# Optimization experiments

Hardware: AMD Instinct MI355X
Metric: run time of the kernel (lower is better)

Reference implementation:

```python
"""Hybrid diffusion / flow-matching backbone block over latent tokens (2 trunk layers).

Inputs:
  x     (BATCH, SEQ, D_MODEL)      noisy latent tokens on a grid of width GRID_W (row = t // GRID_W, col = t % GRID_W)
  c     (BATCH, D_MODEL)           per-sample conditioning vector (timestep + pooled condition)
  ctx   (BATCH, CTX_LEN, D_MODEL)  context tokens, processed as an un-noised prefix by the same layer weights
  c_ctx (D_MODEL,)                 learned constant conditioning vector used for the context tokens
  plus all layer parameters.
Output:
  (BATCH, SEQ, D_MODEL) latent stream after the final RMSNorm.

Layer pattern: even layers = [GQA (qk-RMSNorm, 2-D axial rotary) || 2-D neighbourhood attention]
as parallel head groups of one combined input projection and one output projection; odd layers =
Fourier (2-D DFT, real part) token mixing over 4 channel groups + linear map. Every layer ends with a
gated ConvFFN (depthwise width-3 conv between up-projection and SiLU gate). adaLN shift/scale/gate
modulate every sub-layer; RMSNorm pre-norm; plain residual adds.
"""
import jax, jax.numpy as jnp
from jax import lax

D_MODEL = 1024
BATCH = 4
SEQ = 4096
DEPTH = 2

GRID_W = 64
CTX_LEN = 256
HEAD_DIM_A = 128
HEADS_A = D_MODEL // (2 * HEAD_DIM_A)
KV_HEADS_A = HEADS_A // 2
GROUP_A = HEADS_A // KV_HEADS_A
HEAD_DIM_B = 64
HEADS_B = D_MODEL // (2 * HEAD_DIM_B)
NA_MAX_ROWS = 8
NA_WIN_COLS = 16
Q_BLOCK = 128
FOURIER_GROUPS = 4
D_FF = 2816
CONV_W = 3
ROPE_THETA = 10000.0
ROPE_PAIRS_AXIS = HEAD_DIM_A // 4
EPS = 1e-6
QA_COLS = HEADS_A * HEAD_DIM_A
KA_COLS = KV_HEADS_A * HEAD_DIM_A
B_COLS = HEADS_B * HEAD_DIM_B
Q_COLS = QA_COLS + B_COLS
IN_COLS = Q_COLS + 2 * KA_COLS + 2 * B_COLS
MIX_WIDTH = QA_COLS + B_COLS


def rmsnorm(x, g):
    xf = x.astype(jnp.float32)
    y = xf * lax.rsqrt(jnp.mean(xf * xf, axis=-1, keepdims=True) + EPS)
    return (y * g.astype(jnp.float32)).astype(x.dtype)


def adaln(vec, w, b):
    m = jax.nn.silu(vec) @ w + b
    return jnp.split(m[..., None, :], 6, axis=-1)


def modulate(h, shift, scale):
    return h * (1.0 + scale) + shift


def heads(t, n):
    return t.reshape(*t.shape[:-1], n, -1)


def axial_rope(length):
    t = jnp.arange(length)
    row = (t // GRID_W).astype(jnp.float32)
    col = (t % GRID_W).astype(jnp.float32)
    freqs = ROPE_THETA ** (-jnp.arange(ROPE_PAIRS_AXIS, dtype=jnp.float32) / ROPE_PAIRS_AXIS)
    ang = jnp.concatenate([row[:, None] * freqs, col[:, None] * freqs], axis=-1)
    return jnp.cos(ang)[:, None, :], jnp.sin(ang)[:, None, :]


def apply_rope(x, cos, sin):
    xf = x.astype(jnp.float32).reshape(*x.shape[:-1], -1, 2)
    x0, x1 = xf[..., 0], xf[..., 1]
    out = jnp.stack([x0 * cos - x1 * sin, x0 * sin + x1 * cos], axis=-1)
    return out.reshape(x.shape).astype(x.dtype)


def attend(q, k, v):
    s = jnp.einsum('bqkgd,bskd->bkgqs', q, k).astype(jnp.float32)
    p = jax.nn.softmax(s, axis=-1).astype(v.dtype)
    o = jnp.einsum('bkgqs,bskd->bqkgd', p, v)
    return o.reshape(*o.shape[:2], -1)


def gqa_blocks(q, k, v):
    bn, length = q.shape[:2]
    nb = length // Q_BLOCK
    qb = q.reshape(bn, nb, Q_BLOCK, KV_HEADS_A, GROUP_A, HEAD_DIM_A).transpose(1, 0, 2, 3, 4, 5)
    o = lax.map(lambda qi: attend(qi, k, v), qb)
    return o.transpose(1, 0, 2, 3).reshape(bn, length, -1)


def neighbourhood_attention(q, k, v, ck, cv, rpb):
    bn, length, nh, hd = q.shape
    rows = length // GRID_W
    wr = min(NA_MAX_ROWS, rows)
    grid = lambda t: t.reshape(bn, rows, GRID_W, nh, hd)
    kg, vg = grid(k), grid(v)
    r = jnp.arange(rows)
    col = jnp.arange(GRID_W)
    row_start = jnp.clip(r - wr // 2, 0, rows - wr)
    col_idx = (jnp.clip(col - NA_WIN_COLS // 2, 0, GRID_W - NA_WIN_COLS)[:, None]
               + jnp.arange(NA_WIN_COLS))
    row_off = row_start[:, None] + jnp.arange(wr) - r[:, None] + NA_MAX_ROWS - 1
    col_off = col_idx - col[:, None] + NA_WIN_COLS - 1
    n_win = wr * NA_WIN_COLS

    def row_block(args):
        q_r, r0, off_r = args
        kw = lax.dynamic_slice_in_dim(kg, r0, wr, axis=1)[:, :, col_idx]
        vw = lax.dynamic_slice_in_dim(vg, r0, wr, axis=1)[:, :, col_idx]
        bias = rpb[:, off_r][:, :, col_off].transpose(0, 2, 1, 3)
        s_win = jnp.einsum('bchd,bicjhd->bhcij', q_r, kw).astype(jnp.float32) + bias.astype(jnp.float32)
        s_ctx = jnp.einsum('bchd,bshd->bhcs', q_r, ck).astype(jnp.float32)
        s = jnp.concatenate([s_win.reshape(bn, nh, GRID_W, n_win), s_ctx], axis=-1)
        p = jax.nn.softmax(s, axis=-1).astype(v.dtype)
        p_win = p[..., :n_win].reshape(bn, nh, GRID_W, wr, NA_WIN_COLS)
        o = (jnp.einsum('bhcij,bicjhd->bchd', p_win, vw)
             + jnp.einsum('bhcs,bshd->bchd', p[..., n_win:], cv))
        return o.reshape(bn, GRID_W, nh * hd)

    o = lax.map(row_block, (grid(q).transpose(1, 0, 2, 3, 4), row_start, row_off))
    return o.transpose(1, 0, 2, 3).reshape(bn, length, nh * hd)


def attention_mixer(h, hc, w_in, w_out, q_g, k_g, rpb, ctx_out):
    bn, length, _ = h.shape
    kv_splits = [KA_COLS, 2 * KA_COLS, 2 * KA_COLS + B_COLS]
    qa, qb, ka, va, kb, vb = jnp.split(h @ w_in, [QA_COLS, Q_COLS] + [Q_COLS + s for s in kv_splits], axis=-1)
    cka, cva, ckb, cvb = jnp.split(hc @ w_in[:, Q_COLS:], kv_splits, axis=-1)
    scale_a = HEAD_DIM_A ** -0.5
    scale_b = HEAD_DIM_B ** -0.5
    cos, sin = axial_rope(length)
    qa = apply_rope(rmsnorm(heads(qa, HEADS_A), q_g), cos, sin) * scale_a
    ka = apply_rope(rmsnorm(heads(ka, KV_HEADS_A), k_g), cos, sin)
    cka = rmsnorm(heads(cka, KV_HEADS_A), k_g)
    cva = heads(cva, KV_HEADS_A)
    oa = gqa_blocks(qa, jnp.concatenate([ka, cka], axis=1),
                    jnp.concatenate([heads(va, KV_HEADS_A), cva], axis=1))
    ckb = heads(ckb, HEADS_B)
    cvb = heads(cvb, HEADS_B)
    ob = neighbourhood_attention(heads(qb, HEADS_B) * scale_b, heads(kb, HEADS_B), heads(vb, HEADS_B),
                                 ckb, cvb, rpb)
    y = jnp.concatenate([oa, ob], axis=-1) @ w_out
    if not ctx_out:
        return y, None
    cq = hc @ w_in[:, :Q_COLS]
    cqa, cqb = jnp.split(cq, [QA_COLS], axis=-1)
    cqa = (rmsnorm(heads(cqa, HEADS_A), q_g) * scale_a).reshape(*hc.shape[:2], KV_HEADS_A, GROUP_A, HEAD_DIM_A)
    coa = attend(cqa, cka, cva)
    cqb = (heads(cqb, HEADS_B) * scale_b)[:, :, :, None, :]
    cob = attend(cqb.reshape(*hc.shape[:2], HEADS_B, 1, HEAD_DIM_B), ckb, cvb)
    yc = jnp.concatenate([coa, cob], axis=-1) @ w_out
    return y, yc


def fourier_mixer(h, w_out):
    bn, length, d = h.shape
    hg = h.astype(jnp.float32).reshape(bn, length, FOURIER_GROUPS, d // FOURIER_GROUPS)
    y = jnp.fft.fft2(hg, axes=(1, 3), norm='ortho').real
    return y.reshape(bn, length, d).astype(h.dtype) @ w_out


def conv_ffn(h, w_up, conv_w, conv_b, w_down):
    u = h @ w_up
    up = jnp.pad(u, ((0, 0), (1, 1), (0, 0)))
    u = up[:, :-2] * conv_w[0] + up[:, 1:-1] * conv_w[1] + up[:, 2:] * conv_w[2] + conv_b
    g, val = jnp.split(u, 2, axis=-1)
    return (jax.nn.silu(g) * val) @ w_down


def setup_inputs(seed: int = 0) -> dict:
    key = jax.random.key(seed)
    ks = jax.random.split(key, 20)
    n_even = (DEPTH + 1) // 2
    n_odd = DEPTH // 2
    nrm = lambda k, shape, s: jax.random.normal(k, shape, jnp.float32) * s
    return {
        "x": nrm(ks[0], (BATCH, SEQ, D_MODEL), 1.0),
        "c": nrm(ks[1], (BATCH, D_MODEL), 1.0),
        "ctx": nrm(ks[2], (BATCH, CTX_LEN, D_MODEL), 1.0),
        "c_ctx": nrm(ks[3], (D_MODEL,), 1.0),
        "mod_w": nrm(ks[4], (DEPTH, D_MODEL, 6 * D_MODEL), 0.5 * D_MODEL ** -0.5),
        "mod_b": nrm(ks[5], (DEPTH, 6 * D_MODEL), 0.02),
        "norm1_g": 1.0 + nrm(ks[6], (DEPTH, D_MODEL), 0.02),
        "norm2_g": 1.0 + nrm(ks[7], (DEPTH, D_MODEL), 0.02),
        "attn_w_in": nrm(ks[8], (n_even, D_MODEL, IN_COLS), D_MODEL ** -0.5),
        "attn_w_out": nrm(ks[9], (n_even, MIX_WIDTH, D_MODEL), MIX_WIDTH ** -0.5),
        "q_norm_g": 1.0 + nrm(ks[10], (n_even, HEAD_DIM_A), 0.02),
        "k_norm_g": 1.0 + nrm(ks[11], (n_even, HEAD_DIM_A), 0.02),
        "na_rpb": nrm(ks[12], (n_even, HEADS_B, 2 * NA_MAX_ROWS - 1, 2 * NA_WIN_COLS - 1), 0.1),
        "fourier_w_out": nrm(ks[13], (n_odd, D_MODEL, D_MODEL), D_MODEL ** -0.5),
        "ffn_w_up": nrm(ks[14], (DEPTH, D_MODEL, 2 * D_FF), D_MODEL ** -0.5),
        "ffn_conv_w": nrm(ks[15], (DEPTH, CONV_W, 2 * D_FF), CONV_W ** -0.5),
        "ffn_conv_b": nrm(ks[16], (DEPTH, 2 * D_FF), 0.02),
        "ffn_w_down": nrm(ks[17], (DEPTH, D_FF, D_MODEL), D_FF ** -0.5),
        "final_g": 1.0 + nrm(ks[18], (D_MODEL,), 0.02),
    }


def reference(x, c, ctx, c_ctx, mod_w, mod_b, norm1_g, norm2_g, attn_w_in, attn_w_out, q_norm_g,
              k_norm_g, na_rpb, fourier_w_out, ffn_w_up, ffn_conv_w, ffn_conv_b, ffn_w_down, final_g):
    for i in range(DEPTH):
        ctx_live = any(j % 2 == 0 for j in range(i + 1, DEPTH))
        sh1, sc1, g1, sh2, sc2, g2 = adaln(c, mod_w[i], mod_b[i])
        h = modulate(rmsnorm(x, norm1_g[i]), sh1, sc1)
        need_hc = (i % 2 == 0) or ctx_live
        if need_hc:
            csh1, csc1, cg1, csh2, csc2, cg2 = adaln(c_ctx, mod_w[i], mod_b[i])
            hc = modulate(rmsnorm(ctx, norm1_g[i]), csh1, csc1)
        if i % 2 == 0:
            e = i // 2
            y, yc = attention_mixer(h, hc, attn_w_in[e], attn_w_out[e], q_norm_g[e], k_norm_g[e],
                                    na_rpb[e], ctx_live)
        else:
            y = fourier_mixer(h, fourier_w_out[i // 2])
            yc = fourier_mixer(hc, fourier_w_out[i // 2]) if ctx_live else None
        x = x + g1 * y
        x = x + g2 * conv_ffn(modulate(rmsnorm(x, norm2_g[i]), sh2, sc2),
                              ffn_w_up[i], ffn_conv_w[i], ffn_conv_b[i], ffn_w_down[i])
        if ctx_live:
            ctx = ctx + cg1 * yc
            ctx = ctx + cg2 * conv_ffn(modulate(rmsnorm(ctx, norm2_g[i]), csh2, csc2),
                                       ffn_w_up[i], ffn_conv_w[i], ffn_conv_b[i], ffn_w_down[i])
    return rmsnorm(x, final_g)
```

## Files before the change

kernel.hip:

```cpp
#include <hip/hip_runtime.h>
#include <hip/hip_cooperative_groups.h>
#include <cstdio>
#include <cstdint>
namespace cg = cooperative_groups;

#define LAS __attribute__((address_space(3)))
typedef unsigned short bf16_t;
typedef short bf16x8 __attribute__((ext_vector_type(8)));
typedef short s16x4 __attribute__((ext_vector_type(4)));
typedef short v4i16_t __attribute__((ext_vector_type(4)));
typedef float f32x4 __attribute__((ext_vector_type(4)));
typedef float f32x8 __attribute__((ext_vector_type(8)));
typedef float f32x16 __attribute__((ext_vector_type(16)));
typedef unsigned u32x4 __attribute__((ext_vector_type(4)));
typedef unsigned u32x2 __attribute__((ext_vector_type(2)));

#ifndef SECMASK
#define SECMASK 0xFFFF
#endif
#define SEC(k) ((SECMASK >> (k)) & 1)
#ifndef MK_SPLIT
#define MK_SPLIT 0
#endif

constexpr int NB = 4, LSEQ = 4096, CTXL = 256, LT = LSEQ + CTXL, MQ = NB * LT, ML = NB * LSEQ, DM = 1024, NIN = 2560, FF = 2816, NUP = 5632;
constexpr int NCH = 2, CHROWS = ML / NCH;
constexpr float EPS = 1e-6f;

constexpr size_t WS_WIN = 0;
constexpr size_t WS_WO = WS_WIN + (size_t)NIN * DM * 2;
constexpr size_t WS_WF = WS_WO + (size_t)DM * DM * 2;
constexpr size_t WS_WUP = WS_WF + (size_t)DM * DM * 2;
constexpr size_t WS_WDN = WS_WUP + 2 * (size_t)NUP * DM * 2;
constexpr size_t WS_DFTC = WS_WDN + 2 * (size_t)DM * FF * 2;
constexpr size_t WS_F1 = WS_DFTC + 512 * 256 * 2;
constexpr size_t WS_F2 = WS_F1 + 128 * 128 * 2;
constexpr size_t WS_TW = WS_F2 + 64 * 128 * 2;
constexpr size_t WS_ROPE = WS_TW + 4096 * 8;
constexpr size_t WS_BAR = WS_ROPE + 64 * 32 * 8;
constexpr size_t WS_MOD = WS_BAR + 16384;
constexpr size_t WS_H = WS_MOD + 2 * 5 * 6144 * 4 + (512 << 10);
constexpr size_t WS_R0 = WS_H + (size_t)MQ * DM * 2 + (512 << 10);
constexpr size_t WS_QKV = WS_R0, WS_MIX = WS_QKV + (size_t)MQ * NIN * 2;
constexpr size_t WS_U = WS_R0, WS_ACT = WS_U + (size_t)CHROWS * NUP * 2;
constexpr size_t WS_Z = WS_R0, WS_A1 = WS_Z + (size_t)ML * 2048 * 2, WS_Y = WS_A1 + (size_t)ML * 2048 * 2;
constexpr size_t WS_END0 = WS_ACT + (size_t)ML * FF * 2, WS_END1 = WS_Y + (size_t)ML * DM * 2, WS_END2 = WS_MIX + (size_t)ML * DM * 2;
constexpr size_t WS_END = WS_END0 > WS_END1 ? (WS_END0 > WS_END2 ? WS_END0 : WS_END2) : (WS_END1 > WS_END2 ? WS_END1 : WS_END2);
static_assert(WS_END <= 268435456ull, "workspace map exceeds 256 MiB");
static_assert(WS_H % 256 == 0 && WS_R0 % 256 == 0 && WS_MOD % 256 == 0, "alignment");

constexpr int LDS_BYTES = 147456;

__device__ __forceinline__ unsigned f2bf(float f) { unsigned u = __float_as_uint(f); return (u + 0x7fffu + ((u >> 16) & 1u)) >> 16; }
__device__ __forceinline__ unsigned pk2(float lo, float hi) { return f2bf(lo) | (f2bf(hi) << 16); }
__device__ __forceinline__ float bf2f(unsigned v) { return __uint_as_float(v << 16); }
__device__ __forceinline__ unsigned cvt_pk_bf16(float lo, float hi) { unsigned r; asm volatile("v_cvt_pk_bf16_f32 %0, %1, %2" : "=v"(r) : "v"(lo), "v"(hi)); return r; }
__device__ __forceinline__ float wave_sum(float v) {
#pragma unroll
    for (int o = 1; o < 64; o <<= 1) v += __shfl_xor(v, o);
    return v;
}

namespace pg8 {
constexpr int BM = 256, BK = 64, HALF = 128, HTB = HALF * BK * 2, STAGE_BYTES = 8 * HTB, NXCD = 8, WGM = 8;
__host__ __device__ __forceinline__ int lds_byte(int r, int c) { const int st = (r >> 4) * 2 + (c >> 5), rr = r & 15, cc = c & 31, ob = rr * 64 + cc * 2; return st * 1024 + (ob ^ (((ob >> 9) & 1) << 5)); }
__host__ __device__ __forceinline__ void stage_rc(int b, int& R, int& C) { const int st = b / 1024, sb = b % 1024, swz = sb ^ (((sb >> 9) & 1) << 5); R = (st >> 1) * 16 + swz / 64; C = (st & 1) * 32 + (swz % 64) / 2; }
__host__ __device__ __forceinline__ int perm32(int rho) { const int n = rho >> 4, i = rho & 15; return 8 * (i >> 2) + 4 * n + (i & 3); }

struct Unit { int pm, pn; };
struct Gemm { const bf16_t* A; const bf16_t* Bt; int lda, ldb, K, gs; };

struct StaticOrder {
    int nM, nN, nwg, G, c;
    __host__ __device__ void init(int M, int N, int G_, int c_) { nM = M / BM; nN = N / BM; nwg = nM * nN; G = G_; c = c_; }
    __host__ __device__ bool next(int i, Unit& u) const {
        const long L = (long)i * G + c; if (L >= nwg) return false;
        int wgid = (int)L; { const int q = nwg / NXCD, r = nwg % NXCD, xcd = wgid % NXCD, off = wgid / NXCD; wgid = (xcd < r ? xcd * (q + 1) : r * (q + 1) + (xcd - r) * q) + off; }
        const int nig = WGM * nN, gid = wgid / nig, fm = gid * WGM, gsz = (nM - fm) < WGM ? (nM - fm) : WGM;
        u.pm = fm + ((wgid % nig) % gsz); u.pn = (wgid % nig) / gsz; return true;
    }
};

struct EpiStore {
    static constexpr bool PERM = true;
    bf16_t* O; int ldc;
    __device__ __forceinline__ void operator()(const f32x4 (&acc)[2][2][4][2], const Unit& u, int wr, int wc, int fr, int fq) const {
        const int row0 = u.pm * BM + wr * 64 + fr, col0 = u.pn * BM + wc * 32 + 8 * fq;
#pragma unroll
        for (int ai = 0; ai < 2; ++ai)
#pragma unroll
            for (int m = 0; m < 4; ++m) { bf16_t* rowp = O + (size_t)(row0 + ai * HALF + m * 16) * ldc + col0;
#pragma unroll
                for (int bj = 0; bj < 2; ++bj) { const f32x4 v0 = acc[ai][bj][m][0], v1 = acc[ai][bj][m][1];
                    u32x4 w; w.x = cvt_pk_bf16(v0[0], v0[1]); w.y = cvt_pk_bf16(v0[2], v0[3]); w.z = cvt_pk_bf16(v1[0], v1[1]); w.w = cvt_pk_bf16(v1[2], v1[3]);
                    *(u32x4*)(rowp + bj * HALF) = w; } }
    }
};
struct EpiResid {
    static constexpr bool PERM = true;
    const float* R; float* O; const float* gate;
    __device__ __forceinline__ void operator()(const f32x4 (&acc)[2][2][4][2], const Unit& u, int wr, int wc, int fr, int fq) const {
        const int row0 = u.pm * BM + wr * 64 + fr, col0 = u.pn * BM + wc * 32 + 8 * fq;
        const float* gp = gate + (size_t)((u.pm * BM) >> 12) * 6144 + col0;
        f32x4 gv[2][2];
#pragma unroll
        for (int bj = 0; bj < 2; ++bj)
#pragma unroll
            for (int n = 0; n < 2; ++n) gv[bj][n] = *(const f32x4*)(gp + bj * HALF + 4 * n);
#pragma unroll
        for (int ai = 0; ai < 2; ++ai)
#pragma unroll
            for (int m = 0; m < 4; ++m) { const size_t ro = (size_t)(row0 + ai * HALF + m * 16) * DM + col0;
#pragma unroll
                for (int bj = 0; bj < 2; ++bj)
#pragma unroll
                    for (int n = 0; n < 2; ++n) { const size_t idx = ro + bj * HALF + 4 * n;
                        const f32x4 r = *(const f32x4*)(R + idx);
                        *(f32x4*)(O + idx) = r + gv[bj][n] * acc[ai][bj][m][n]; } }
    }
};

template <class Epi>
__device__ __forceinline__ void gemm_phase(LAS unsigned char* lds, const Gemm g, const StaticOrder& S, const Epi& E) {
    const int tid = threadIdx.x, wid = __builtin_amdgcn_readfirstlane(tid >> 6), lane = tid & 63, wr = wid >> 2, wc = wid & 3, fr = lane & 15, fq = lane >> 4;
    const int K = g.K, nt = K / BK;
    unsigned voffA[2], voffB[2];
#pragma unroll
    for (int i = 0; i < 2; ++i) { int R, C; stage_rc(tid * 16 + i * 8192, R, C); const int Rb = Epi::PERM ? ((R & ~31) + perm32(R & 31)) : R;
        voffA[i] = (unsigned)(R * g.lda + C) * 2u; voffB[i] = (unsigned)(Rb * g.ldb + C) * 2u; }
    const size_t kstep = (size_t)(BK * 2);
    const size_t hstepA = (size_t)HALF * g.lda * 2, hstepB = (size_t)HALF * g.ldb * 2;
    const unsigned ldsw = (unsigned)wid * 1024u;
    const int aoff = lds_byte(wr * 64 + fr, fq * 8), boff = lds_byte(wc * 32 + fr, fq * 8);
    const int gmask = (1 << g.gs) - 1;
#define PG8_APTR(u) ((const char*)g.A + (size_t)(u).pm * 2 * hstepA + (size_t)((u).pn >> g.gs) * (size_t)K * 2)
#define PG8_BPTR(u) ((const char*)g.Bt + (size_t)((u).pn & gmask) * 2 * hstepB)
#define PG8_SA(b, h) (((b) * 2 + (h)) * HTB)
#define PG8_SB(b, h) ((4 + (b) * 2 + (h)) * HTB)
#define PG8_STAGE(bufoff, gbase, voff) do { _Pragma("unroll") for (int _i = 0; _i < 2; ++_i) \
        __builtin_amdgcn_global_load_lds((const unsigned*)((const char*)(gbase) + (voff)[_i]), (LAS unsigned*)(lds + (bufoff) + ldsw + _i * 8192), 16, 0, 0); } while (0)
#define PG8_LDA(dst, b, h) do { _Pragma("unroll") for (int m = 0; m < 4; ++m) _Pragma("unroll") for (int k = 0; k < 2; ++k) dst[m][k] = *(const LAS bf16x8*)(lds + PG8_SA(b, h) + aoff + m * 2048 + k * 1024); } while (0)
#define PG8_LDB(dst, b, h) do { _Pragma("unroll") for (int n = 0; n < 2; ++n) _Pragma("unroll") for (int k = 0; k < 2; ++k) dst[n][k] = *(const LAS bf16x8*)(lds + PG8_SB(b, h) + boff + n * 2048 + k * 1024); } while (0)
#define PG8_MMA(ai, bj, At, Bt) do { __builtin_amdgcn_s_setprio(1); _Pragma("unroll") for (int m = 0; m < 4; ++m) _Pragma("unroll") for (int n = 0; n < 2; ++n) _Pragma("unroll") for (int k = 0; k < 2; ++k) \
        acc[ai][bj][m][n] = __builtin_amdgcn_mfma_f32_16x16x32_bf16(Bt[n][k], At[m][k], acc[ai][bj][m][n], 0, 0, 0); __builtin_amdgcn_s_setprio(0); } while (0)
#define PG8_WAIT_V(n) asm volatile("s_waitcnt vmcnt(" #n ")" ::: "memory")
#define PG8_WAIT_L(n) asm volatile("s_waitcnt lgkmcnt(" #n ")" ::: "memory")
#define PG8_BAR __builtin_amdgcn_s_barrier()
#define PG8_SCHED __builtin_amdgcn_sched_barrier(0)
    Unit cur, nxt; int ui = 0;
    if (!S.next(0, cur)) return;
    f32x4 acc[2][2][4][2];
#pragma unroll
    for (int a = 0; a < 2; ++a)
#pragma unroll
        for (int b = 0; b < 2; ++b)
#pragma unroll
            for (int m = 0; m < 4; ++m)
#pragma unroll
                for (int n = 0; n < 2; ++n) acc[a][b][m][n] = (f32x4){0.f, 0.f, 0.f, 0.f};
    bf16x8 At[4][2], B0[2][2], B1[2][2];
    const char* cA = PG8_APTR(cur); const char* cB = PG8_BPTR(cur);
    PG8_STAGE(PG8_SB(0, 0), cB, voffB); PG8_STAGE(PG8_SB(0, 1), cB + hstepB, voffB); PG8_STAGE(PG8_SA(0, 0), cA, voffA); PG8_STAGE(PG8_SA(0, 1), cA + hstepA, voffA);
    if (wr == 1) PG8_BAR;
    PG8_WAIT_V(2); PG8_BAR;
    PG8_STAGE(PG8_SB(1, 0), cB + kstep, voffB); PG8_STAGE(PG8_SA(1, 0), cA + kstep, voffA); PG8_STAGE(PG8_SB(1, 1), cB + hstepB + kstep, voffB);
    PG8_WAIT_V(6); PG8_BAR;
    for (;;) {
        const bool has_next = S.next(ui + 1, nxt);
        const char* nA = has_next ? PG8_APTR(nxt) : cA; const char* nB = has_next ? PG8_BPTR(nxt) : cB;
        for (int t = 0; t < nt; t += 2) {
            const bool last = (t == nt - 2);
            const char* a1 = cA + (size_t)(t + 1) * kstep;
            const char* a2 = last ? nA : cA + (size_t)(t + 2) * kstep; const char* b2 = last ? nB : cB + (size_t)(t + 2) * kstep;
            const char* a3 = a2 + kstep; const char* b3 = b2 + kstep;
            PG8_LDB(B0, 0, 0); PG8_LDB(B1, 0, 1); PG8_SCHED; PG8_LDA(At, 0, 0); PG8_STAGE(PG8_SA(1, 1), a1 + hstepA, voffA);
            PG8_WAIT_V(8); PG8_WAIT_L(0); PG8_BAR; PG8_MMA(0, 0, At, B0); PG8_MMA(0, 1, At, B1); PG8_BAR; PG8_SCHED;
            PG8_LDA(At, 0, 1); PG8_STAGE(PG8_SB(0, 0), b2, voffB); PG8_STAGE(PG8_SB(0, 1), b2 + hstepB, voffB); PG8_STAGE(PG8_SA(0, 0), a2, voffA);
            PG8_WAIT_V(8); PG8_WAIT_L(0); PG8_BAR; PG8_MMA(1, 0, At, B0); PG8_MMA(1, 1, At, B1); PG8_BAR; PG8_SCHED;
            PG8_LDB(B0, 1, 0); PG8_LDB(B1, 1, 1); PG8_SCHED; PG8_LDA(At, 1, 0); PG8_STAGE(PG8_SA(0, 1), a2 + hstepA, voffA);
            PG8_WAIT_V(8); PG8_WAIT_L(0); PG8_BAR; PG8_MMA(0, 0, At, B0); PG8_MMA(0, 1, At, B1); PG8_BAR; PG8_SCHED;
            PG8_LDA(At, 1, 1); PG8_STAGE(PG8_SB(1, 0), b3, voffB); PG8_STAGE(PG8_SB(1, 1), b3 + hstepB, voffB); PG8_STAGE(PG8_SA(1, 0), a3, voffA);
            PG8_WAIT_V(8); PG8_WAIT_L(0); PG8_BAR; PG8_MMA(1, 0, At, B0); PG8_MMA(1, 1, At, B1); PG8_BAR; PG8_SCHED;
        }
        if (wr == 0) PG8_BAR;
        E(acc, cur, wr, wc, fr, fq);
        if (!has_next) break;
#pragma unroll
        for (int a = 0; a < 2; ++a)
#pragma unroll
            for (int b = 0; b < 2; ++b)
#pragma unroll
                for (int m = 0; m < 4; ++m)
#pragma unroll
                    for (int n = 0; n < 2; ++n) acc[a][b][m][n] = (f32x4){0.f, 0.f, 0.f, 0.f};
        cur = nxt; cA = nA; cB = nB; ++ui;
        if (wr == 1) PG8_BAR;
    }
    PG8_WAIT_V(0);
    PG8_BAR;
#undef PG8_APTR
#undef PG8_BPTR
#undef PG8_SA
#undef PG8_SB
#undef PG8_STAGE
#undef PG8_LDA
#undef PG8_LDB
#undef PG8_MMA
#undef PG8_WAIT_V
#undef PG8_WAIT_L
#undef PG8_BAR
#undef PG8_SCHED
}
}

namespace att {
constexpr int D = 128, NW = 8, QBLK = 32, KVBLK = 64;
constexpr float SCALE = 0.088388347648318440f;
constexpr float THR = 8.f;
constexpr int LDQ = NIN, LDK = NIN, LDO = DM;
constexpr size_t SHM_V = KVBLK * D * 2, SHM_K = KVBLK * D * 2, SHM_ATTN = 2 * SHM_V + 2 * SHM_K + NW * 64 * 4;
#define KSWZ(row, colB) ((row) * 256 + ((colB) ^ (((row) & 7) << 4)))
#define SBAR() __builtin_amdgcn_sched_barrier(0)
__device__ __forceinline__ int crow(int r, int hi) { return (r & 3) + 8 * (r >> 2) + 4 * hi; }
__device__ __forceinline__ unsigned cvtpk(float lo, float hi) { unsigned r; asm volatile("v_cvt_pk_bf16_f32 %0, %1, %2" : "=v"(r) : "v"(lo), "v"(hi)); return r; }

__device__ __forceinline__ void partialSM(f32x16& p0, f32x16& p1, float& m_reg, float& mn, float& alpha) {
  constexpr float C = SCALE * 1.4426950408889634f;
  float pmax = p0[0];
#pragma unroll
  for (int r = 1; r < 16; ++r) pmax = fmaxf(pmax, p0[r]);
#pragma unroll
  for (int r = 0; r < 16; ++r) pmax = fmaxf(pmax, p1[r]);
  { auto rr = __builtin_amdgcn_permlane32_swap(__float_as_uint(pmax), __float_as_uint(pmax), false, false);
    pmax = fmaxf(__uint_as_float(rr[0]), __uint_as_float(rr[1])); }
  if (__builtin_expect(__all(pmax - m_reg <= THR / SCALE), 1)) { mn = m_reg; alpha = 1.f; }
  else { mn = fmaxf(m_reg, pmax); alpha = __builtin_amdgcn_exp2f((m_reg - mn) * C); m_reg = mn; }
  float mnC = -mn * C;
#pragma unroll
  for (int r = 0; r < 16; ++r) p0[r] = fmaf(p0[r], C, mnC);
#pragma unroll
  for (int r = 0; r < 16; ++r) p1[r] = fmaf(p1[r], C, mnC);
#pragma unroll
  for (int r = 0; r < 16; ++r) p0[r] = __builtin_amdgcn_exp2f(p0[r]);
}
__device__ __forceinline__ void finishSM(f32x16& p0, f32x16& p1, float alpha, float& l_reg, bf16x8& pa0, bf16x8& pa1, bf16x8& pa2, bf16x8& pa3) {
#pragma unroll
  for (int r = 0; r < 16; ++r) p1[r] = __builtin_amdgcn_exp2f(p1[r]);
  float ps = 0;
#pragma unroll
  for (int r = 0; r < 16; ++r) ps += p0[r];
#pragma unroll
  for (int r = 0; r < 16; ++r) ps += p1[r];
  { auto rr = __builtin_amdgcn_permlane32_swap(__float_as_uint(ps), __float_as_uint(ps), false, false);
    ps = __uint_as_float(rr[0]) + __uint_as_float(rr[1]); }
  l_reg = l_reg * alpha + ps;
#define PK4(P, BASE, OUT) do { unsigned a0 = cvtpk(P[BASE + 0], P[BASE + 1]), a1 = cvtpk(P[BASE + 2], P[BASE + 3]);   \
    unsigned b0 = cvtpk(P[BASE + 4], P[BASE + 5]), b1 = cvtpk(P[BASE + 6], P[BASE + 7]);                              \
    auto r0 = __builtin_amdgcn_permlane32_swap(a0, b0, false, false); auto r1 = __builtin_amdgcn_permlane32_swap(a1, b1, false, false); \
    u32x4 w = {r0[0], r1[0], r0[1], r1[1]}; OUT = *reinterpret_cast<bf16x8*>(&w); } while (0)
  PK4(p0, 0, pa0); PK4(p0, 8, pa1); PK4(p1, 0, pa2); PK4(p1, 8, pa3);
#undef PK4
}
__device__ __forceinline__ void qkt(f32x16& p0, f32x16& p1, const bf16_t* Ks, const bf16x8* qr, int r32, int hi) {
  p0 = f32x16{}; p1 = f32x16{};
#pragma unroll
  for (int d0 = 0; d0 < 8; ++d0) { int cb = (d0 * 16 + hi * 8) * 2;
    bf16x8 b0 = *reinterpret_cast<const bf16x8*>((const char*)Ks + KSWZ(r32, cb));
    bf16x8 b1 = *reinterpret_cast<const bf16x8*>((const char*)Ks + KSWZ(32 + r32, cb));
// ... 395 lines not shown
            for (int e = 0; e < 8; ++e) { wg[j][e] = cw[j * NUP + c + e]; wv[j][e] = cw[j * NUP + FF + c + e]; }
#pragma unroll
        for (int e = 0; e < 8; ++e) { bg[e] = cb[c + e]; bv[e] = cb[FF + c + e]; }
        float pg[8], pv[8], cg_[8], cv_[8], ng[8], nv[8];
        auto ld = [&](int t, float* g8, float* v8) {
            if (t < 0 || t >= CHROWS || ((t >> 12) != (t0 >> 12))) {
#pragma unroll
                for (int e = 0; e < 8; ++e) { g8[e] = 0.f; v8[e] = 0.f; }
            } else {
                const u32x4 a = *(const u32x4*)(U + (size_t)t * NUP + np), bq = *(const u32x4*)(U + (size_t)t * NUP + np + 128);
#pragma unroll
                for (int e = 0; e < 4; ++e) { g8[2 * e] = bf2f(a[e] & 0xffffu); g8[2 * e + 1] = bf2f(a[e] >> 16); v8[2 * e] = bf2f(bq[e] & 0xffffu); v8[2 * e + 1] = bf2f(bq[e] >> 16); }
            }
        };
        ld(t0 - 1, pg, pv); ld(t0, cg_, cv_);
#pragma unroll
        for (int i = 0; i < RCH; ++i) {
            ld(t0 + i + 1, ng, nv);
            float y[8];
#pragma unroll
            for (int e = 0; e < 8; ++e) {
                const float gg = pg[e] * wg[0][e] + cg_[e] * wg[1][e] + ng[e] * wg[2][e] + bg[e];
                const float vv = pv[e] * wv[0][e] + cv_[e] * wv[1][e] + nv[e] * wv[2][e] + bv[e];
                y[e] = gg / (1.f + __expf(-gg)) * vv;
            }
            u32x4 w; w.x = pk2(y[0], y[1]); w.y = pk2(y[2], y[3]); w.z = pk2(y[4], y[5]); w.w = pk2(y[6], y[7]);
            *(u32x4*)(ACT + ((size_t)chunk * CHROWS + t0 + i) * FF + c) = w;
#pragma unroll
            for (int e = 0; e < 8; ++e) { pg[e] = cg_[e]; pv[e] = cv_[e]; cg_[e] = ng[e]; cv_[e] = nv[e]; }
        }
    }
}

template <int STAGE>
__device__ __forceinline__ void fft_phase(const bf16_t* __restrict__ IN, bf16_t* __restrict__ OUT, const bf16_t* __restrict__ F, const float2* __restrict__ TW, LAS unsigned char* lds, int G, int bx) {
    constexpr int MB = STAGE == 1 ? 8 : 4, PITCH = 528;
    const int tid = threadIdx.x, wid = __builtin_amdgcn_readfirstlane(tid >> 6), lane = tid & 63, n = lane & 15, kq = lane >> 4;
    for (int it = bx; it < 1024; it += G) {
        const int g = it & 3, t = (it >> 2) & 63, b = it >> 8;
#pragma unroll
        for (int i = 0; i < 8; ++i) { const int cid = tid + 512 * i, row = cid >> 5, cc = cid & 31, ri = row >> 6, tt = row & 63;
            const size_t srow = STAGE == 1 ? ((size_t)b * 4096 + tt * 64 + t) : (((size_t)b * 64 + t) * 64 + tt);
            const u32x4 v = *(const u32x4*)(IN + srow * 2048 + g * 512 + ri * 256 + cc * 8);
            *(LAS u32x4*)(lds + row * PITCH + cc * 16) = v; }
        __syncthreads();
        f32x4 acc[MB][2];
#pragma unroll
        for (int mb = 0; mb < MB; ++mb) { acc[mb][0] = (f32x4){0.f, 0.f, 0.f, 0.f}; acc[mb][1] = (f32x4){0.f, 0.f, 0.f, 0.f}; }
#pragma unroll 1
        for (int ks = 0; ks < 4; ++ks) {
            bf16x8 bfr[2];
#pragma unroll
            for (int j = 0; j < 2; ++j) { const int nb = 2 * wid + j;
                const LAS unsigned char* p = lds + (ks * 32 + 8 * kq + (n >> 2)) * PITCH + (nb * 16 + 4 * (n & 3)) * 2;
                const s16x4 lo = vtr(p), hi = vtr(p + 4 * PITCH);
                bfr[j] = (bf16x8){lo[0], lo[1], lo[2], lo[3], hi[0], hi[1], hi[2], hi[3]}; }
#pragma unroll
            for (int mb = 0; mb < MB; ++mb) { const bf16x8 afr = *(const bf16x8*)(F + (mb * 16 + n) * 128 + ks * 32 + 8 * kq);
                acc[mb][0] = __builtin_amdgcn_mfma_f32_16x16x32_bf16(afr, bfr[0], acc[mb][0], 0, 0, 0);
                acc[mb][1] = __builtin_amdgcn_mfma_f32_16x16x32_bf16(afr, bfr[1], acc[mb][1], 0, 0, 0); }
        }
        if constexpr (STAGE == 1) {
#pragma unroll
            for (int mb = 0; mb < 4; ++mb)
#pragma unroll
                for (int jj = 0; jj < 4; ++jj) { const int k1 = mb * 16 + 4 * kq + jj; const float2 cs = TW[k1 * t];
                    bf16_t* orow = OUT + (((size_t)b * 64 + k1) * 64 + t) * 2048 + g * 512;
#pragma unroll
                    for (int j = 0; j < 2; ++j) { const float re = acc[mb][j][jj], im = acc[mb + 4][j][jj]; const int col = (2 * wid + j) * 16 + n;
                        orow[col] = (bf16_t)f2bf(re * cs.x + im * cs.y); orow[256 + col] = (bf16_t)f2bf(im * cs.x - re * cs.y); } }
        } else {
#pragma unroll
            for (int mb = 0; mb < 4; ++mb)
#pragma unroll
                for (int jj = 0; jj < 4; ++jj) { const int k2 = mb * 16 + 4 * kq + jj;
                    bf16_t* orow = OUT + ((size_t)b * 4096 + t + 64 * k2) * 1024 + g * 256;
#pragma unroll
                    for (int j = 0; j < 2; ++j) orow[(2 * wid + j) * 16 + n] = (bf16_t)f2bf(acc[mb][j][jj] * (1.f / 1024.f)); }
        }
        __syncthreads();
    }
}

#define FFN_CHUNK(l, ch) \
    if (RUN) { pg8::Gemm g{H + (size_t)(ch) * CHROWS * DM, (const bf16_t*)(ws + WS_WUP) + (size_t)(l) * NUP * DM, DM, DM, DM, 30}; pg8::StaticOrder S; S.init(CHROWS, NUP, G, bx); pg8::EpiStore E{U, NUP}; if (SEC(2)) pg8::gemm_phase(lds, g, S, E); } \
    SEAM(); \
    if (SEC(8) && RUN) convgate_phase(U, ACT, a.in[I_CW] + (size_t)(l) * 3 * NUP, a.in[I_CB] + (size_t)(l) * NUP, ch, G, bx); \
    SEAM();
#define FFN_LAYER(l) \
    if (SEC(1) && RUN) norm_mod_phase(a.out, nullptr, false, a.in[I_N2G] + (l) * DM, MOD + (size_t)(l) * 5 * 6144, 3, H, G, bx); \
    SEAM(); \
    FFN_CHUNK(l, 0) FFN_CHUNK(l, 1) \
    if (RUN) { pg8::Gemm g{ACT, (const bf16_t*)(ws + WS_WDN) + (size_t)(l) * DM * FF, FF, FF, FF, 30}; pg8::StaticOrder S; S.init(ML, DM, G, bx); pg8::EpiResid E{a.out, a.out, MOD + (size_t)(l) * 5 * 6144 + 5 * 1024}; if (SEC(6)) pg8::gemm_phase(lds, g, S, E); } \
    SEAM();
static_assert(NCH == 2, "FFN_LAYER expands two chunks");
constexpr int NPH = 10 + 4 * NCH + 10;
__global__ void __launch_bounds__(512, 2) fwd_kernel(Args a) {
    extern __shared__ __attribute__((aligned(16))) unsigned char lds_g[];
    LAS unsigned char* lds = (LAS unsigned char*)lds_g;
    const int G = gridDim.x, bx = blockIdx.x;
    const int vcu = (G % 8 == 0) ? (bx % 8) * (G / 8) + bx / 8 : bx;
    unsigned char* ws = a.ws;
    bf16_t* H = (bf16_t*)(ws + WS_H); bf16_t* QKV = (bf16_t*)(ws + WS_QKV); bf16_t* MIX = (bf16_t*)(ws + WS_MIX);
    bf16_t* U = (bf16_t*)(ws + WS_U); bf16_t* ACT = (bf16_t*)(ws + WS_ACT);
    bf16_t* Z = (bf16_t*)(ws + WS_Z); bf16_t* A1 = (bf16_t*)(ws + WS_A1); bf16_t* Y = (bf16_t*)(ws + WS_Y);
    float* MOD = (float*)(ws + WS_MOD);
    const int lo = a.ph_lo, hi = a.ph_hi;
    int ph = 0;
    volatile LAS unsigned* xst = (volatile LAS unsigned*)(lds + LDS_BYTES - 16);
    if (threadIdx.x == 0) { xst[0] = 0u; xst[1] = 0u; }
    __syncthreads();
    const XcdBarrier xbar = xcd_barrier_post((unsigned*)(ws + WS_BAR), xst);
    if (hi < 0) cg::this_grid().sync();
#if MK_SPLIT
#define SEAM() do { ++ph; } while (0)
#else
#define SEAM() do { if (lo <= ph && ph + 1 < hi) xcd_barrier(xbar); ++ph; } while (0)
#endif
#define RUN (lo <= ph && ph < hi)


    if (SEC(0) && RUN) p0_prologue(a, lds, G, bx);
    SEAM();
    if (SEC(1) && RUN) norm_mod_phase(a.in[I_X], a.in[I_CTX], true, a.in[I_N1G], MOD, 0, H, G, bx);
    SEAM();
    if (RUN) { pg8::Gemm g{H, (const bf16_t*)(ws + WS_WIN), DM, DM, DM, 30}; pg8::StaticOrder S; S.init(MQ, NIN, G, bx); pg8::EpiStore E{QKV, NIN}; if (SEC(2)) pg8::gemm_phase(lds, g, S, E); }
    SEAM();
    if (SEC(3) && RUN) qknorm_phase(QKV, a.in[I_QG], a.in[I_KG], (const float2*)(ws + WS_ROPE), G, bx);
    SEAM();
    if ((SEC(4) || SEC(5)) && RUN) attention_phase(QKV, a.in[I_RPB], MIX, lds_g, lds, G, vcu);
    SEAM();
    if (RUN) { pg8::Gemm g{MIX, (const bf16_t*)(ws + WS_WO), DM, DM, DM, 30}; pg8::StaticOrder S; S.init(ML, DM, G, bx); pg8::EpiResid E{a.in[I_X], a.out, MOD + 2048}; if (SEC(6)) pg8::gemm_phase(lds, g, S, E); }
    SEAM();
    FFN_LAYER(0);
    if (SEC(1) && RUN) norm_mod_phase(a.out, nullptr, false, a.in[I_N1G] + DM, MOD + 5 * 6144, 0, H, G, bx);
    SEAM();
    if (RUN) { pg8::Gemm g{H, (const bf16_t*)(ws + WS_DFTC), DM, 256, 256, 1}; pg8::StaticOrder S; S.init(ML, 2048, G, bx); pg8::EpiStore E{Z, 2048}; if (SEC(2)) pg8::gemm_phase(lds, g, S, E); }
    SEAM();
    if (SEC(7) && RUN) fft_phase<1>(Z, A1, (const bf16_t*)(ws + WS_F1), (const float2*)(ws + WS_TW), lds, G, bx);
    SEAM();
    if (SEC(7) && RUN) fft_phase<2>(A1, Y, (const bf16_t*)(ws + WS_F2), (const float2*)(ws + WS_TW), lds, G, bx);
    SEAM();
    if (RUN) { pg8::Gemm g{Y, (const bf16_t*)(ws + WS_WF), DM, DM, DM, 30}; pg8::StaticOrder S; S.init(ML, DM, G, bx); pg8::EpiResid E{a.out, a.out, MOD + 5 * 6144 + 2048}; if (SEC(6)) pg8::gemm_phase(lds, g, S, E); }
    SEAM();
    FFN_LAYER(1);
    if (SEC(9) && RUN) final_norm_phase(a.out, a.in[I_FG], G, bx);
#undef SEAM
#undef RUN
}

extern "C" void kernel_launch(void* const* d_in, const int* in_sizes, int n_in, void* d_out, int out_size, void* d_ws, size_t ws_size, hipStream_t stream) {
    static int grid = 0;
    if (grid == 0) {
        if (n_in != 19 || in_sizes[0] != ML * DM || out_size != ML * DM || ws_size < WS_END) { fprintf(stderr, "kernel_launch: unexpected shapes (n_in %d, in0 %d, out %d, ws %zu < %zu)\n", n_in, n_in > 0 ? in_sizes[0] : -1, out_size, ws_size, (size_t)WS_END); grid = -1; return; }
        int dev = 0, cus = 0, per_cu = 0;
        hipGetDevice(&dev);
        hipDeviceGetAttribute(&cus, hipDeviceAttributeMultiprocessorCount, dev);
        if (hipFuncSetAttribute((const void*)fwd_kernel, hipFuncAttributeMaxDynamicSharedMemorySize, LDS_BYTES) != hipSuccess) { fprintf(stderr, "kernel_launch: hipFuncSetAttribute failed\n"); grid = -1; return; }
        if (hipOccupancyMaxActiveBlocksPerMultiprocessor(&per_cu, (const void*)fwd_kernel, 512, LDS_BYTES) != hipSuccess || per_cu < 1) { fprintf(stderr, "kernel_launch: occupancy query says %d\n", per_cu); per_cu = 1; }
        (void)hipGetLastError();
        grid = cus * (per_cu > 1 ? 1 : per_cu);
        if (grid <= 0) grid = 256;
    }
    if (grid < 0) return;
    Args a{};
    for (int i = 0; i < 19; ++i) a.in[i] = (const float*)d_in[i];
    a.out = (float*)d_out; a.ws = (unsigned char*)d_ws;
#if MK_SPLIT
    for (int p = 0; p < NPH + 2; ++p) { a.ph_lo = p; a.ph_hi = p + 1; hipLaunchKernelGGL(fwd_kernel, dim3(grid), dim3(512), LDS_BYTES, stream, a); }
#else
    a.ph_lo = 0; a.ph_hi = 1000;
    if (hipMemsetAsync((char*)d_ws + WS_BAR, 0, 16384, stream) != hipSuccess) { fprintf(stderr, "kernel_launch: memset failed\n"); return; }
    void* args[] = {&a};
    hipError_t e = hipLaunchCooperativeKernel((const void*)fwd_kernel, dim3(grid), dim3(512), args, LDS_BYTES, stream);
    if (e != hipSuccess) fprintf(stderr, "kernel_launch: cooperative launch failed: %s (grid %d)\n", hipGetErrorString(e), grid);
#endif
}
```

Baseline: 1.574 ms.

## Fuse depthwise conv and SiLU gate into FFN up-projection GEMM epilogue

```diff
diff --git a/kernel.hip b/kernel.hip
--- a/kernel.hip
+++ b/kernel.hip
@@ -42,7 +42,7 @@
 constexpr size_t WS_H = WS_MOD + 2 * 5 * 6144 * 4 + (512 << 10);
 constexpr size_t WS_R0 = WS_H + (size_t)MQ * DM * 2 + (512 << 10);
 constexpr size_t WS_QKV = WS_R0, WS_MIX = WS_QKV + (size_t)MQ * NIN * 2;
-constexpr size_t WS_U = WS_R0, WS_ACT = WS_U + (size_t)CHROWS * NUP * 2;
+constexpr size_t WS_ACT = WS_R0;
 constexpr size_t WS_Z = WS_R0, WS_A1 = WS_Z + (size_t)ML * 2048 * 2, WS_Y = WS_A1 + (size_t)ML * 2048 * 2;
 constexpr size_t WS_END0 = WS_ACT + (size_t)ML * FF * 2, WS_END1 = WS_Y + (size_t)ML * DM * 2, WS_END2 = WS_MIX + (size_t)ML * DM * 2;
 constexpr size_t WS_END = WS_END0 > WS_END1 ? (WS_END0 > WS_END2 ? WS_END0 : WS_END2) : (WS_END1 > WS_END2 ? WS_END1 : WS_END2);
@@ -68,11 +68,12 @@
 __host__ __device__ __forceinline__ int perm32(int rho) { const int n = rho >> 4, i = rho & 15; return 8 * (i >> 2) + 4 * n + (i & 3); }
 
 struct Unit { int pm, pn; };
-struct Gemm { const bf16_t* A; const bf16_t* Bt; int lda, ldb, K, gs; };
+struct Gemm { const bf16_t* A; const bf16_t* Bt; int lda, ldb, K, gs, mstep, moff; };
 
 struct StaticOrder {
     int nM, nN, nwg, G, c;
     __host__ __device__ void init(int M, int N, int G_, int c_) { nM = M / BM; nN = N / BM; nwg = nM * nN; G = G_; c = c_; }
+    __host__ __device__ void init_tiles(int nM_, int nN_, int G_, int c_) { nM = nM_; nN = nN_; nwg = nM * nN; G = G_; c = c_; }
     __host__ __device__ bool next(int i, Unit& u) const {
         const long L = (long)i * G + c; if (L >= nwg) return false;
         int wgid = (int)L; { const int q = nwg / NXCD, r = nwg % NXCD, xcd = wgid % NXCD, off = wgid / NXCD; wgid = (xcd < r ? xcd * (q + 1) : r * (q + 1) + (xcd - r) * q) + off; }
@@ -84,7 +85,7 @@
 struct EpiStore {
     static constexpr bool PERM = true;
     bf16_t* O; int ldc;
-    __device__ __forceinline__ void operator()(const f32x4 (&acc)[2][2][4][2], const Unit& u, int wr, int wc, int fr, int fq) const {
+    __device__ __forceinline__ void operator()(const f32x4 (&acc)[2][2][4][2], const Unit& u, int wr, int wc, int fr, int fq, LAS unsigned char*) const {
         const int row0 = u.pm * BM + wr * 64 + fr, col0 = u.pn * BM + wc * 32 + 8 * fq;
 #pragma unroll
         for (int ai = 0; ai < 2; ++ai)
@@ -99,7 +100,7 @@
 struct EpiResid {
     static constexpr bool PERM = true;
     const float* R; float* O; const float* gate;
-    __device__ __forceinline__ void operator()(const f32x4 (&acc)[2][2][4][2], const Unit& u, int wr, int wc, int fr, int fq) const {
+    __device__ __forceinline__ void operator()(const f32x4 (&acc)[2][2][4][2], const Unit& u, int wr, int wc, int fr, int fq, LAS unsigned char*) const {
         const int row0 = u.pm * BM + wr * 64 + fr, col0 = u.pn * BM + wc * 32 + 8 * fq;
         const float* gp = gate + (size_t)((u.pm * BM) >> 12) * 6144 + col0;
         f32x4 gv[2][2];
@@ -117,6 +118,87 @@
                     for (int n = 0; n < 2; ++n) { const size_t idx = ro + bj * HALF + 4 * n;
                         const f32x4 r = *(const f32x4*)(R + idx);
                         *(f32x4*)(O + idx) = r + gv[bj][n] * acc[ai][bj][m][n]; } }
+    }
+};
+
+__device__ __forceinline__ float dppf(float old, float src, const int ctrl_sel) {
+    const int o = __float_as_int(old), v = __float_as_int(src); int r;
+    if (ctrl_sel == 0) r = __builtin_amdgcn_update_dpp(o, v, 0x111, 0xf, 0xf, false);
+    else if (ctrl_sel == 1) r = __builtin_amdgcn_update_dpp(o, v, 0x101, 0xf, 0xf, false);
+    else if (ctrl_sel == 2) r = __builtin_amdgcn_update_dpp(o, v, 0x121, 0xf, 0xf, false);
+    else r = __builtin_amdgcn_update_dpp(o, v, 0x12F, 0xf, 0xf, false);
+    return __int_as_float(r);
+}
+struct EpiConvGate {
+    static constexpr bool PERM = true;
+    bf16_t* ACT; const float* cw; const float* cb;
+    __device__ __forceinline__ void operator()(const f32x4 (&acc)[2][2][4][2], const Unit& u, int wr, int wc, int fr, int fq, LAS unsigned char* xl) const {
+        LAS float* X = (LAS float*)xl;
+#define XIDX(w_r, a_i, e_d, b_j) ((((((w_r) * 4 + wc) * 2 + (a_i)) * 2 + (e_d)) * 2 + (b_j)) * 32 + 8 * fq)
+        if (fr == 0) {
+#pragma unroll
+            for (int ai = 0; ai < 2; ++ai)
+#pragma unroll
+                for (int bj = 0; bj < 2; ++bj)
+#pragma unroll
+                    for (int n = 0; n < 2; ++n) *(LAS f32x4*)&X[XIDX(wr, ai, 0, bj) + 4 * n] = acc[ai][bj][0][n];
+        }
+        if (fr == 15) {
+#pragma unroll
+            for (int ai = 0; ai < 2; ++ai)
+#pragma unroll
+                for (int bj = 0; bj < 2; ++bj)
+#pragma unroll
+                    for (int n = 0; n < 2; ++n) *(LAS f32x4*)&X[XIDX(wr, ai, 1, bj) + 4 * n] = acc[ai][bj][3][n];
+        }
+        asm volatile("s_waitcnt lgkmcnt(0)" ::: "memory");
+        __builtin_amdgcn_s_barrier();
+        const int grow0 = u.pm * 254 - 1;
+#pragma unroll
+        for (int n = 0; n < 2; ++n) {
+            const int col = u.pn * 128 + wc * 32 + 8 * fq + 4 * n;
+            const f32x4 wg0 = *(const f32x4*)(cw + col), wg1 = *(const f32x4*)(cw + NUP + col), wg2 = *(const f32x4*)(cw + 2 * NUP + col), bg = *(const f32x4*)(cb + col);
+            const f32x4 wv0 = *(const f32x4*)(cw + FF + col), wv1 = *(const f32x4*)(cw + NUP + FF + col), wv2 = *(const f32x4*)(cw + 2 * NUP + FF + col), bv = *(const f32x4*)(cb + FF + col);
+#pragma unroll
+            for (int ai = 0; ai < 2; ++ai) {
+                f32x4 ep[2], en[2];
+#pragma unroll
+                for (int bj = 0; bj < 2; ++bj) {
+                    if (wr == 1) ep[bj] = *(LAS f32x4*)&X[XIDX(0, ai, 1, bj) + 4 * n];
+                    else if (ai == 1) ep[bj] = *(LAS f32x4*)&X[XIDX(1, 0, 1, bj) + 4 * n];
+                    else ep[bj] = (f32x4){0.f, 0.f, 0.f, 0.f};
+                    if (wr == 0) en[bj] = *(LAS f32x4*)&X[XIDX(1, ai, 0, bj) + 4 * n];
+                    else if (ai == 0) en[bj] = *(LAS f32x4*)&X[XIDX(0, 1, 0, bj) + 4 * n];
+                    else en[bj] = (f32x4){0.f, 0.f, 0.f, 0.f};
+                }
+#pragma unroll
+                for (int m = 0; m < 4; ++m) {
+                    const int r = ai * 128 + wr * 64 + m * 16 + fr, gr = grow0 + r;
+                    const bool pz = (gr & 4095) == 0, nz = (gr & 4095) == 4095;
+                    f32x4 pv[2], nv[2];
+#pragma unroll
+                    for (int bj = 0; bj < 2; ++bj)
+#pragma unroll
+                        for (int j = 0; j < 4; ++j) {
+                            const float cur = acc[ai][bj][m][n][j];
+                            const float pe = (m > 0) ? dppf(0.f, acc[ai][bj][m > 0 ? m - 1 : 0][n][j], 2) : ep[bj][j];
+                            const float ne = (m < 3) ? dppf(0.f, acc[ai][bj][m < 3 ? m + 1 : 3][n][j], 3) : en[bj][j];
+                            const float p = dppf(pe, cur, 0), q = dppf(ne, cur, 1);
+                            pv[bj][j] = pz ? 0.f : p; nv[bj][j] = nz ? 0.f : q;
+                        }
+                    const f32x4 gg = pv[0] * wg0 + acc[ai][0][m][n] * wg1 + nv[0] * wg2 + bg;
+                    const f32x4 vv = pv[1] * wv0 + acc[ai][1][m][n] * wv1 + nv[1] * wv2 + bv;
+                    float y[4];
+#pragma unroll
+                    for (int j = 0; j < 4; ++j) y[j] = gg[j] * __builtin_amdgcn_rcpf(1.f + __expf(-gg[j])) * vv[j];
+                    if (r >= 1 && r <= 254 && gr < ML) {
+                        u32x2 w; w.x = cvt_pk_bf16(y[0], y[1]); w.y = cvt_pk_bf16(y[2], y[3]);
+                        *(u32x2*)(ACT + (size_t)gr * FF + col) = w;
+                    }
+                }
+            }
+        }
+#undef XIDX
     }
 };
 
@@ -133,7 +215,7 @@
     const unsigned ldsw = (unsigned)wid * 1024u;
     const int aoff = lds_byte(wr * 64 + fr, fq * 8), boff = lds_byte(wc * 32 + fr, fq * 8);
     const int gmask = (1 << g.gs) - 1;
-#define PG8_APTR(u) ((const char*)g.A + (size_t)(u).pm * 2 * hstepA + (size_t)((u).pn >> g.gs) * (size_t)K * 2)
+#define PG8_APTR(u) ((const char*)g.A + ((long)(u).pm * g.mstep + g.moff) * (long)g.lda * 2 + (size_t)((u).pn >> g.gs) * (size_t)K * 2)
 #define PG8_BPTR(u) ((const char*)g.Bt + (size_t)((u).pn & gmask) * 2 * hstepB)
 #define PG8_SA(b, h) (((b) * 2 + (h)) * HTB)
 #define PG8_SB(b, h) ((4 + (b) * 2 + (h)) * HTB)
@@ -183,7 +265,7 @@
             PG8_WAIT_V(8); PG8_WAIT_L(0); PG8_BAR; PG8_MMA(1, 0, At, B0); PG8_MMA(1, 1, At, B1); PG8_BAR; PG8_SCHED;
         }
         if (wr == 0) PG8_BAR;
-        E(acc, cur, wr, wc, fr, fq);
+        E(acc, cur, wr, wc, fr, fq, lds + STAGE_BYTES);
         if (!has_next) break;
 #pragma unroll
         for (int a = 0; a < 2; ++a)
@@ -745,18 +827,14 @@
     }
 }
 
-#define FFN_CHUNK(l, ch) \
-    if (RUN) { pg8::Gemm g{H + (size_t)(ch) * CHROWS * DM, (const bf16_t*)(ws + WS_WUP) + (size_t)(l) * NUP * DM, DM, DM, DM, 30}; pg8::StaticOrder S; S.init(CHROWS, NUP, G, bx); pg8::EpiStore E{U, NUP}; if (SEC(2)) pg8::gemm_phase(lds, g, S, E); } \
-    SEAM(); \
-    if (SEC(8) && RUN) convgate_phase(U, ACT, a.in[I_CW] + (size_t)(l) * 3 * NUP, a.in[I_CB] + (size_t)(l) * NUP, ch, G, bx); \
-    SEAM();
 #define FFN_LAYER(l) \
     if (SEC(1) && RUN) norm_mod_phase(a.out, nullptr, false, a.in[I_N2G] + (l) * DM, MOD + (size_t)(l) * 5 * 6144, 3, H, G, bx); \
     SEAM(); \
-    FFN_CHUNK(l, 0) FFN_CHUNK(l, 1) \
-    if (RUN) { pg8::Gemm g{ACT, (const bf16_t*)(ws + WS_WDN) + (size_t)(l) * DM * FF, FF, FF, FF, 30}; pg8::StaticOrder S; S.init(ML, DM, G, bx); pg8::EpiResid E{a.out, a.out, MOD + (size_t)(l) * 5 * 6144 + 5 * 1024}; if (SEC(6)) pg8::gemm_phase(lds, g, S, E); } \
-    SEAM();
-static_assert(NCH == 2, "FFN_LAYER expands two chunks");
+    if (RUN) { pg8::Gemm g{H, (const bf16_t*)(ws + WS_WUP) + (size_t)(l) * NUP * DM, DM, DM, DM, 30, 254, -1}; pg8::StaticOrder S; S.init_tiles(65, NUP / 256, G, bx); \
+        pg8::EpiConvGate E{ACT, a.in[I_CW] + (size_t)(l) * 3 * NUP, a.in[I_CB] + (size_t)(l) * NUP}; if (SEC(2)) pg8::gemm_phase(lds, g, S, E); } \
+    SEAM(); \
+    if (RUN) { pg8::Gemm g{ACT, (const bf16_t*)(ws + WS_WDN) + (size_t)(l) * DM * FF, FF, FF, FF, 30, 256, 0}; pg8::StaticOrder S; S.init(ML, DM, G, bx); pg8::EpiResid E{a.out, a.out, MOD + (size_t)(l) * 5 * 6144 + 5 * 1024}; if (SEC(6)) pg8::gemm_phase(lds, g, S, E); } \
+    SEAM();
 constexpr int NPH = 10 + 4 * NCH + 10;
 __global__ void __launch_bounds__(512, 2) fwd_kernel(Args a) {
     extern __shared__ __attribute__((aligned(16))) unsigned char lds_g[];
@@ -765,7 +843,7 @@
     const int vcu = (G % 8 == 0) ? (bx % 8) * (G / 8) + bx / 8 : bx;
     unsigned char* ws = a.ws;
     bf16_t* H = (bf16_t*)(ws + WS_H); bf16_t* QKV = (bf16_t*)(ws + WS_QKV); bf16_t* MIX = (bf16_t*)(ws + WS_MIX);
-    bf16_t* U = (bf16_t*)(ws + WS_U); bf16_t* ACT = (bf16_t*)(ws + WS_ACT);
+    bf16_t* ACT = (bf16_t*)(ws + WS_ACT);
     bf16_t* Z = (bf16_t*)(ws + WS_Z); bf16_t* A1 = (bf16_t*)(ws + WS_A1); bf16_t* Y = (bf16_t*)(ws + WS_Y);
     float* MOD = (float*)(ws + WS_MOD);
     const int lo = a.ph_lo, hi = a.ph_hi;
@@ -787,24 +865,24 @@
     SEAM();
     if (SEC(1) && RUN) norm_mod_phase(a.in[I_X], a.in[I_CTX], true, a.in[I_N1G], MOD, 0, H, G, bx);
     SEAM();
-    if (RUN) { pg8::Gemm g{H, (const bf16_t*)(ws + WS_WIN), DM, DM, DM, 30}; pg8::StaticOrder S; S.init(MQ, NIN, G, bx); pg8::EpiStore E{QKV, NIN}; if (SEC(2)) pg8::gemm_phase(lds, g, S, E); }
+    if (RUN) { pg8::Gemm g{H, (const bf16_t*)(ws + WS_WIN), DM, DM, DM, 30, 256, 0}; pg8::StaticOrder S; S.init(MQ, NIN, G, bx); pg8::EpiStore E{QKV, NIN}; if (SEC(2)) pg8::gemm_phase(lds, g, S, E); }
     SEAM();
     if (SEC(3) && RUN) qknorm_phase(QKV, a.in[I_QG], a.in[I_KG], (const float2*)(ws + WS_ROPE), G, bx);
     SEAM();
     if ((SEC(4) || SEC(5)) && RUN) attention_phase(QKV, a.in[I_RPB], MIX, lds_g, lds, G, vcu);
     SEAM();
-    if (RUN) { pg8::Gemm g{MIX, (const bf16_t*)(ws + WS_WO), DM, DM, DM, 30}; pg8::StaticOrder S; S.init(ML, DM, G, bx); pg8::EpiResid E{a.in[I_X], a.out, MOD + 2048}; if (SEC(6)) pg8::gemm_phase(lds, g, S, E); }
+    if (RUN) { pg8::Gemm g{MIX, (const bf16_t*)(ws + WS_WO), DM, DM, DM, 30, 256, 0}; pg8::StaticOrder S; S.init(ML, DM, G, bx); pg8::EpiResid E{a.in[I_X], a.out, MOD + 2048}; if (SEC(6)) pg8::gemm_phase(lds, g, S, E); }
     SEAM();
     FFN_LAYER(0);
     if (SEC(1) && RUN) norm_mod_phase(a.out, nullptr, false, a.in[I_N1G] + DM, MOD + 5 * 6144, 0, H, G, bx);
     SEAM();
-    if (RUN) { pg8::Gemm g{H, (const bf16_t*)(ws + WS_DFTC), DM, 256, 256, 1}; pg8::StaticOrder S; S.init(ML, 2048, G, bx); pg8::EpiStore E{Z, 2048}; if (SEC(2)) pg8::gemm_phase(lds, g, S, E); }
+    if (RUN) { pg8::Gemm g{H, (const bf16_t*)(ws + WS_DFTC), DM, 256, 256, 1, 256, 0}; pg8::StaticOrder S; S.init(ML, 2048, G, bx); pg8::EpiStore E{Z, 2048}; if (SEC(2)) pg8::gemm_phase(lds, g, S, E); }
     SEAM();
     if (SEC(7) && RUN) fft_phase<1>(Z, A1, (const bf16_t*)(ws + WS_F1), (const float2*)(ws + WS_TW), lds, G, bx);
     SEAM();
     if (SEC(7) && RUN) fft_phase<2>(A1, Y, (const bf16_t*)(ws + WS_F2), (const float2*)(ws + WS_TW), lds, G, bx);
     SEAM();
-    if (RUN) { pg8::Gemm g{Y, (const bf16_t*)(ws + WS_WF), DM, DM, DM, 30}; pg8::StaticOrder S; S.init(ML, DM, G, bx); pg8::EpiResid E{a.out, a.out, MOD + 5 * 6144 + 2048}; if (SEC(6)) pg8::gemm_phase(lds, g, S, E); }
+    if (RUN) { pg8::Gemm g{Y, (const bf16_t*)(ws + WS_WF), DM, DM, DM, 30, 256, 0}; pg8::StaticOrder S; S.init(ML, DM, G, bx); pg8::EpiResid E{a.out, a.out, MOD + 5 * 6144 + 2048}; if (SEC(6)) pg8::gemm_phase(lds, g, S, E); }
     SEAM();
     FFN_LAYER(1);
     if (SEC(9) && RUN) final_norm_phase(a.out, a.in[I_FG], G, bx);
```

Result: faster. 1.476 ms (-6.2%).
